# Optimization experiments

Measured on AMD Instinct MI355X. Metric: run time of the kernel, lower is better.

The kernel has to match this reference:

```python
import jax, jax.numpy as jnp
from jax import lax

D_MODEL = 1024
BATCH = 8
SEQ = 4096
DEPTH = 2
DEC_BATCH = 32
DEC_SEQ = 32
PAST_LEN = 2048

CHUNK = 64
Q_BLOCK = 128
MIX_WIDTH = D_MODEL
FOX_HEADS = 8
FOX_HEAD_DIM = MIX_WIDTH // 2 // FOX_HEADS
FOX_WIDTH = FOX_HEADS * FOX_HEAD_DIM
MLA_HEADS = 4
MLA_NOPE_DIM = 128
MLA_ROPE_DIM = 64
MLA_V_DIM = MIX_WIDTH // 2 // MLA_HEADS
MLA_WIDTH = MLA_HEADS * MLA_V_DIM
MLA_Q_RANK = 256
MLA_KV_RANK = 128
ROPE_THETA = 10000.0
N_MEM = 256
X_HEADS = 4
X_HEAD_DIM = D_MODEL // X_HEADS
D_FF = 4 * D_MODEL
EPS = 1e-6
FORGET_BIAS = 2.0
IN_SPLITS = [FOX_WIDTH, 2 * FOX_WIDTH, 3 * FOX_WIDTH, 3 * FOX_WIDTH + FOX_HEADS,
             3 * FOX_WIDTH + FOX_HEADS + MLA_Q_RANK,
             3 * FOX_WIDTH + FOX_HEADS + MLA_Q_RANK + MLA_KV_RANK]
IN_COLS = 3 * FOX_WIDTH + FOX_HEADS + MLA_Q_RANK + MLA_KV_RANK + MLA_ROPE_DIM


def rmsnorm(x, g):
    xf = x.astype(jnp.float32)
    y = xf * lax.rsqrt(jnp.mean(jnp.square(xf), axis=-1, keepdims=True) + EPS)
    return (y * g.astype(jnp.float32)).astype(x.dtype)


def rope(x, pos):
    half = x.shape[-1] // 2
    inv = ROPE_THETA ** (-jnp.arange(half, dtype=jnp.float32) / half)
    ang = pos.astype(jnp.float32)[:, None] * inv[None, :]
    shape = (1, x.shape[1]) + (1,) * (x.ndim - 3) + (half,)
    cos = jnp.cos(ang).reshape(shape)
    sin = jnp.sin(ang).reshape(shape)
    xf = x.astype(jnp.float32)
    x1, x2 = xf[..., :half], xf[..., half:]
    return jnp.concatenate([x1 * cos - x2 * sin, x2 * cos + x1 * sin], axis=-1).astype(x.dtype)


def attend(q, k, v, q_pos, k_pos, mask_kind, f_q=None, f_k=None):
    scale = q.shape[-1] ** -0.5
    s = jnp.einsum("bqhd,bkhd->bhqk", q, k).astype(jnp.float32) * scale
    if f_q is not None:
        s = s + (jnp.swapaxes(f_q, 1, 2)[:, :, :, None] - jnp.swapaxes(f_k, 1, 2)[:, :, None, :])
    if mask_kind == "frame":
        allowed = k_pos[None, :] <= q_pos[:, None]
    else:
        allowed = (k_pos[None, :] // CHUNK) <= (q_pos[:, None] // CHUNK)
    s = jnp.where(allowed[None, None], s, -jnp.inf)
    p = jax.nn.softmax(s, axis=-1)
    return jnp.einsum("bhqk,bkhd->bqhd", p.astype(v.dtype), v)


def sweep_attention(q, k, v, q_pos, k_pos, mask_kind, f_q=None, f_k=None):
    b, sq, h, _ = q.shape
    if sq % Q_BLOCK != 0:
        return attend(q, k, v, q_pos, k_pos, mask_kind, f_q, f_k)
    nb = sq // Q_BLOCK

    def to_blocks(a):
        return jnp.moveaxis(a.reshape((b, nb, Q_BLOCK) + a.shape[2:]), 1, 0)

    qb = to_blocks(q)
    pb = q_pos.reshape(nb, Q_BLOCK)
    if f_q is None:
        out = lax.map(lambda a: attend(a[0], k, v, a[1], k_pos, mask_kind), (qb, pb))
    else:
        out = lax.map(lambda a: attend(a[0], k, v, a[1], k_pos, mask_kind, a[2], f_k),
                      (qb, pb, to_blocks(f_q)))
    return jnp.moveaxis(out, 0, 1).reshape(b, sq, h, v.shape[-1])


def memory_kv(mem, g, w_mk, w_mv):
    b, n, _ = mem.shape
    m = rmsnorm(mem, g)
    return ((m @ w_mk).reshape(b, n, X_HEADS, X_HEAD_DIM),
            (m @ w_mv).reshape(b, n, X_HEADS, X_HEAD_DIM))


def cross_attention(h, mk, mv, w_xq, w_xo):
    b, s, _ = h.shape
    q = (h @ w_xq).reshape(b, s, X_HEADS, X_HEAD_DIM)
    sc = jnp.einsum("bqhd,bkhd->bhqk", q, mk).astype(jnp.float32) * (X_HEAD_DIM ** -0.5)
    p = jax.nn.softmax(sc, axis=-1)
    o = jnp.einsum("bhqk,bkhd->bqhd", p.astype(mv.dtype), mv)
    return o.reshape(b, s, X_HEADS * X_HEAD_DIM) @ w_xo


def setup_inputs(seed: int = 0) -> dict:
    key = jax.random.key(seed)
    ks = jax.random.split(key, 28)
    f32 = jnp.float32

    def nrm(i, shape, scale=1.0):
        return jax.random.normal(ks[i], shape, f32) * scale

    def gain(i, shape):
        return 1.0 + 0.1 * nrm(i, shape)

    return {
        "x_prompt": nrm(0, (BATCH, SEQ, D_MODEL)),
        "x_sample": nrm(1, (DEC_BATCH, DEC_SEQ, D_MODEL)),
        "mem_prompt": nrm(2, (BATCH, N_MEM, D_MODEL)),
        "cache_fox_k": nrm(3, (DEPTH, DEC_BATCH, PAST_LEN, FOX_HEADS, FOX_HEAD_DIM)),
        "cache_fox_v": nrm(4, (DEPTH, DEC_BATCH, PAST_LEN, FOX_HEADS, FOX_HEAD_DIM)),
        "cache_fox_logf": jax.nn.log_sigmoid(FORGET_BIAS + nrm(5, (DEPTH, DEC_BATCH, PAST_LEN, FOX_HEADS))),
        "cache_mla_ckv": nrm(6, (DEPTH, DEC_BATCH, PAST_LEN, MLA_KV_RANK)),
        "cache_mla_krope": nrm(7, (DEPTH, DEC_BATCH, PAST_LEN, MLA_ROPE_DIM)),
        "cache_mem_k": nrm(8, (DEPTH, DEC_BATCH, N_MEM, X_HEADS, X_HEAD_DIM)),
        "cache_mem_v": nrm(9, (DEPTH, DEC_BATCH, N_MEM, X_HEADS, X_HEAD_DIM)),
        "norm_mix": gain(10, (DEPTH, D_MODEL)),
        "w_in": nrm(11, (DEPTH, D_MODEL, IN_COLS), D_MODEL ** -0.5),
        "b_forget": FORGET_BIAS + 0.1 * nrm(12, (DEPTH, FOX_HEADS)),
        "mla_q_norm": gain(13, (DEPTH, MLA_Q_RANK)),
        "w_uq": nrm(14, (DEPTH, MLA_Q_RANK, MLA_HEADS * (MLA_NOPE_DIM + MLA_ROPE_DIM)), MLA_Q_RANK ** -0.5),
        "mla_kv_norm": gain(15, (DEPTH, MLA_KV_RANK)),
        "w_ukv": nrm(16, (DEPTH, MLA_KV_RANK, MLA_HEADS * (MLA_NOPE_DIM + MLA_V_DIM)), MLA_KV_RANK ** -0.5),
        "w_out": nrm(17, (DEPTH, MIX_WIDTH, D_MODEL), MIX_WIDTH ** -0.5),
        "norm_cross": gain(18, (DEPTH, D_MODEL)),
        "norm_mem": gain(19, (DEPTH, D_MODEL)),
        "w_xq": nrm(20, (DEPTH, D_MODEL, X_HEADS * X_HEAD_DIM), D_MODEL ** -0.5),
        "w_mk": nrm(21, (DEPTH, D_MODEL, X_HEADS * X_HEAD_DIM), D_MODEL ** -0.5),
        "w_mv": nrm(22, (DEPTH, D_MODEL, X_HEADS * X_HEAD_DIM), D_MODEL ** -0.5),
        "w_xo": nrm(23, (DEPTH, X_HEADS * X_HEAD_DIM, D_MODEL), (X_HEADS * X_HEAD_DIM) ** -0.5),
        "norm_mlp": gain(24, (DEPTH, D_MODEL)),
        "w_up": nrm(25, (DEPTH, D_MODEL, D_FF), D_MODEL ** -0.5),
        "w_down": nrm(26, (DEPTH, D_FF, D_MODEL), D_FF ** -0.5),
        "norm_final": gain(27, (D_MODEL,)),
    }


def reference(x_prompt, x_sample, mem_prompt, cache_fox_k, cache_fox_v, cache_fox_logf,
              cache_mla_ckv, cache_mla_krope, cache_mem_k, cache_mem_v,
              norm_mix, w_in, b_forget, mla_q_norm, w_uq, mla_kv_norm, w_ukv, w_out,
              norm_cross, norm_mem, w_xq, w_mk, w_mv, w_xo, norm_mlp, w_up, w_down, norm_final):

    def mixers(h, pos, l, past):
        b, s, _ = h.shape
        z = h @ w_in[l]
        q_f, k_f, v_f, g_f, c_q, c_kv, k_r = jnp.split(z, IN_SPLITS, axis=-1)
        q_f = q_f.reshape(b, s, FOX_HEADS, FOX_HEAD_DIM)
        k_f = k_f.reshape(b, s, FOX_HEADS, FOX_HEAD_DIM)
        v_f = v_f.reshape(b, s, FOX_HEADS, FOX_HEAD_DIM)
        logf = jax.nn.log_sigmoid((g_f + b_forget[l]).astype(jnp.float32))
        c_kv = rmsnorm(c_kv, mla_kv_norm[l])
        k_r = rope(k_r, pos)
        rows = (k_f, v_f, logf, c_kv, k_r)
        if past is None:
            kf, vf, lf, ckv, kr, k_pos = k_f, v_f, logf, c_kv, k_r, pos
        else:
            pk, pv, plf, pckv, pkr = past
            kf = jnp.concatenate([pk, k_f], axis=1)
            vf = jnp.concatenate([pv, v_f], axis=1)
            lf = jnp.concatenate([plf.astype(jnp.float32), logf], axis=1)
            ckv = jnp.concatenate([pckv, c_kv], axis=1)
            kr = jnp.concatenate([pkr, k_r], axis=1)
            k_pos = jnp.arange(pk.shape[1] + s)
        cum = jnp.cumsum(lf, axis=1)
        fox = sweep_attention(q_f, kf, vf, pos, k_pos, "frame", cum[:, -s:], cum)
        sk = ckv.shape[1]
        q_m = (rmsnorm(c_q, mla_q_norm[l]) @ w_uq[l]).reshape(b, s, MLA_HEADS, MLA_NOPE_DIM + MLA_ROPE_DIM)
        q_m = jnp.concatenate([q_m[..., :MLA_NOPE_DIM], rope(q_m[..., MLA_NOPE_DIM:], pos)], axis=-1)
        kv = (ckv @ w_ukv[l]).reshape(b, sk, MLA_HEADS, MLA_NOPE_DIM + MLA_V_DIM)
        k_m = jnp.concatenate([kv[..., :MLA_NOPE_DIM],
                               jnp.broadcast_to(kr[:, :, None, :], (b, sk, MLA_HEADS, MLA_ROPE_DIM))], axis=-1)
        mla = sweep_attention(q_m, k_m, kv[..., MLA_NOPE_DIM:], pos, k_pos, "chunk")
        mixed = jnp.concatenate([fox.reshape(b, s, FOX_WIDTH), mla.reshape(b, s, MLA_WIDTH)], axis=-1)
        return mixed @ w_out[l], rows

    def layer(x, pos, l, past, mk, mv):
        mix, rows = mixers(rmsnorm(x, norm_mix[l]), pos, l, past)
        x = x + mix
        x = x + cross_attention(rmsnorm(x, norm_cross[l]), mk, mv, w_xq[l], w_xo[l])
        hm = rmsnorm(x, norm_mlp[l])
        x = x + jnp.square(jax.nn.relu(hm @ w_up[l])) @ w_down[l]
        return x, rows

    pos_p = jnp.arange(x_prompt.shape[1])
    pos_s = cache_fox_k.shape[2] + jnp.arange(x_sample.shape[1])
    xp, xs = x_prompt, x_sample
    rows_p, rows_s, mk_p, mv_p = [], [], [], []
    for l in range(DEPTH):
        mk, mv = memory_kv(mem_prompt, norm_mem[l], w_mk[l], w_mv[l])
        xp, rp = layer(xp, pos_p, l, None, mk, mv)
        past = (cache_fox_k[l], cache_fox_v[l], cache_fox_logf[l], cache_mla_ckv[l], cache_mla_krope[l])
        xs, rs = layer(xs, pos_s, l, past, cache_mem_k[l], cache_mem_v[l])
        rows_p.append(rp)
        rows_s.append(rs)
        mk_p.append(mk)
        mv_p.append(mv)

    def stack(rows, i):
        return jnp.stack([r[i] for r in rows])

    y_prompt = rmsnorm(xp, norm_final)
    y_sample = rmsnorm(xs, norm_final)
    return (y_prompt, y_sample,
            stack(rows_p, 0), stack(rows_p, 1), stack(rows_p, 2), stack(rows_p, 3), stack(rows_p, 4),
            jnp.stack(mk_p), jnp.stack(mv_p),
            stack(rows_s, 0), stack(rows_s, 1), stack(rows_s, 2), stack(rows_s, 3), stack(rows_s, 4))
```

## Files before the change

kernel.hip:

```cpp
#include <hip/hip_runtime.h>
#include <hip/hip_cooperative_groups.h>
#include <stdint.h>
#include <string.h>
#include <stdio.h>
namespace cg = cooperative_groups;

#ifndef COOP
#define COOP 1
#endif

#ifndef FOX_KT
#define FOX_KT 128
#endif
#ifndef FOX_PF
#define FOX_PF true
#endif
#ifndef MLA_PF
#define MLA_PF true
#endif
#ifndef LB_MIN
#define LB_MIN 2
#endif
#ifndef BM_BIG
#define BM_BIG 256
// ... 461 lines not shown
#pragma unroll
  for (int j = 0; j < NR; j++) {
    float ss = 0.f;
#pragma unroll
    for (int i = 0; i < 4; i++) ss += v[j][i][0] * v[j][i][0] + v[j][i][1] * v[j][i][1] + v[j][i][2] * v[j][i][2] + v[j][i][3] * v[j][i][3];
    ss = wave_sum(ss);
    const float rs = rsqrtf(ss * (1.f / 1024.f) + 1e-6f);
    if (j < nvalid) {
#pragma unroll
      for (int i = 0; i < 4; i++) {
        if (F32OUT) {
          f32x4 w;
          w[0] = v[j][i][0] * rs * gg[i][0]; w[1] = v[j][i][1] * rs * gg[i][1]; w[2] = v[j][i][2] * rs * gg[i][2]; w[3] = v[j][i][3] * rs * gg[i][3];
          *(f32x4*)((float*)dbase + (size_t)j * dstride + i * 256 + lane * 4) = w;
        } else {
          u32x2 w;
          w[0] = pk2(v[j][i][0] * rs * gg[i][0], v[j][i][1] * rs * gg[i][1]);
          w[1] = pk2(v[j][i][2] * rs * gg[i][2], v[j][i][3] * rs * gg[i][3]);
          *(u32x2*)((u16*)dbase + (size_t)j * dstride + i * 256 + lane * 4) = w;
        }
      }
    }
  }
}

DI void cvt_job(const float* __restrict__ src, u16* __restrict__ dst, int nseg, size_t seglen, size_t sstride, size_t dstride, int wv) {
  const size_t upseg = seglen / 8;
  const size_t total = upseg * nseg;
  const size_t stride = (size_t)get_nblk() * NTHR;
  for (size_t u0 = (size_t)get_bid() * NTHR + get_tid(wv); u0 < total; u0 += 4 * stride) {
    f32x4 a[4], b[4];
    size_t so[4], dd[4];
#pragma unroll
    for (int q = 0; q < 4; q++) {
      const size_t u = u0 + q * stride;
      const size_t uu = u < total ? u : u0;
      const size_t sg = uu / upseg, off = (uu - sg * upseg) * 8;
      so[q] = sg * sstride + off; dd[q] = sg * dstride + off;
      a[q] = *(const f32x4*)(src + so[q]);
      b[q] = *(const f32x4*)(src + so[q] + 4);
    }
#pragma unroll
    for (int q = 0; q < 4; q++) {
      if (u0 + q * stride < total) {
        u32x4 w;
        w[0] = pk2(a[q][0], a[q][1]); w[1] = pk2(a[q][2], a[q][3]); w[2] = pk2(b[q][0], b[q][1]); w[3] = pk2(b[q][2], b[q][3]);
        *(u32x4*)(dst + dd[q]) = w;
      }
    }
  }
}

DI void transpose_job(const float* __restrict__ src, u16* __restrict__ dst, int K, int N, int Npad, int& rot, char* smem, int wv) {
  float* tile = (float*)smem;
  const int tk = K / 64, tn = Npad / 64, ntiles = tk * tn;
  const int G = get_nblk();
  const int tid = get_tid(wv);
  for (int t = (get_bid() + G - (rot % G)) % G; t < ntiles; t += G) {
    const int k0 = (t % tk) * 64, n0 = (t / tk) * 64;
    float v[8];
#pragma unroll
    for (int i = 0; i < 8; i++) {
      const int k = i * 8 + (tid >> 6), n = tid & 63;
      v[i] = (n0 + n < N) ? src[(size_t)(k0 + k) * N + n0 + n] : 0.f;
    }
    __syncthreads();
#pragma unroll
    for (int i = 0; i < 8; i++) {
      const int k = i * 8 + (tid >> 6), n = tid & 63;
      tile[k * 65 + n] = v[i];
    }
    __syncthreads();
#pragma unroll
    for (int i = 0; i < 4; i++) {
      const int n = i * 16 + (tid >> 5), k = (tid & 31) * 2;
      *(unsigned*)(dst + (size_t)(n0 + n) * K + k0 + k) = pk2(tile[k * 65 + n], tile[(k + 1) * 65 + n]);
    }
  }
  rot += ntiles;
}

DI u16* wt_ptr(const Params& P, int l, size_t eoff) { return (u16*)(P.ws + WS_WT) + (size_t)l * WE_LAYER + eoff; }

DI void phase_prep(const Params& P, char* smem) {
  const int tid = get_tid(P.wv), lane = tid & 63;
  const int gw = get_bid() * NWV + (tid >> 6), nw = get_nblk() * NWV;
  int rot = 0;
  for (int l = 0; l < NL; l++) {
    transpose_job(P.in[11] + (size_t)l * 1024 * INC, wt_ptr(P, l, WE_IN), 1024, INC, INP, rot, smem, P.wv);
    transpose_job(P.in[14] + (size_t)l * 256 * 768, wt_ptr(P, l, WE_UQ), 256, 768, 768, rot, smem, P.wv);
    transpose_job(P.in[16] + (size_t)l * 128 * 1024, wt_ptr(P, l, WE_UKV), 128, 1024, 1024, rot, smem, P.wv);
    transpose_job(P.in[17] + (size_t)l * 1024 * 1024, wt_ptr(P, l, WE_OUT), 1024, 1024, 1024, rot, smem, P.wv);
    transpose_job(P.in[20] + (size_t)l * 1024 * 1024, wt_ptr(P, l, WE_XQ), 1024, 1024, 1024, rot, smem, P.wv);
    transpose_job(P.in[21] + (size_t)l * 1024 * 1024, wt_ptr(P, l, WE_MKV), 1024, 1024, 1024, rot, smem, P.wv);
    transpose_job(P.in[22] + (size_t)l * 1024 * 1024, wt_ptr(P, l, WE_MKV) + (size_t)1024 * 1024, 1024, 1024, 1024, rot, smem, P.wv);
    transpose_job(P.in[23] + (size_t)l * 1024 * 1024, wt_ptr(P, l, WE_XO), 1024, 1024, 1024, rot, smem, P.wv);
    transpose_job(P.in[25] + (size_t)l * 1024 * 4096, wt_ptr(P, l, WE_UP), 1024, 4096, 4096, rot, smem, P.wv);
    transpose_job(P.in[26] + (size_t)l * 4096 * 1024, wt_ptr(P, l, WE_DN), 4096, 1024, 1024, rot, smem, P.wv);
  }
  {
    f32x2* rt = (f32x2*)(P.ws + WS_ROPE);
    for (int i = get_bid() * NTHR + tid; i < 4096 * 32; i += get_nblk() * NTHR) {
      const int pos = i >> 5, j = i & 31;
      const float inv = powf(10000.f, -(float)j / 32.f);
      const float ang = (float)pos * inv;
      f32x2 cs; cs[0] = cosf(ang); cs[1] = sinf(ang);
      rt[i] = cs;
    }
  }
  for (int l = 0; l < NL; l++) {
    const size_t seg = (size_t)DB * NMEM * 1024;
    cvt_job(P.in[8] + l * seg, (u16*)(P.ws + WS_MEMK) + ((size_t)l * MB + NB) * NMEM * 1024, 1, seg, 0, 0, P.wv);
    cvt_job(P.in[9] + l * seg, (u16*)(P.ws + WS_MEMV) + ((size_t)l * MB + NB) * NMEM * 1024, 1, seg, 0, 0, P.wv);
  }
  for (int rr = gw; rr < NL * NB * NMEM; rr += nw) {
    const int l = rr / (NB * NMEM), row = rr % (NB * NMEM);
    rms_rows<1, false>(P.in[2] + (size_t)row * 1024, 0, 1, P.in[19] + l * 1024, (u16*)(P.ws + WS_HMEM) + (size_t)rr * 1024, 0, lane);
  }
  {
    const size_t n4 = (size_t)TT * 256;
    const size_t np4 = (size_t)TP * 256;
    const size_t stride = (size_t)get_nblk() * NTHR;
    for (size_t i0 = (size_t)get_bid() * NTHR + tid; i0 < n4; i0 += 4 * stride) {
      f32x4 v[4];
#pragma unroll
      for (int q = 0; q < 4; q++) {
        const size_t i = i0 + q * stride;
        const size_t ii = i < n4 ? i : i0;
        v[q] = (ii < np4) ? *(const f32x4*)(P.in[0] + ii * 4) : *(const f32x4*)(P.in[1] + (ii - np4) * 4);
      }
#pragma unroll
      for (int q = 0; q < 4; q++) {
        const size_t i = i0 + q * stride;
        if (i < n4) *(f32x4*)(P.out + i * 4) = v[q];
      }
    }
  }
}

DI void phase_norm(const Params& P, const float* g, int cache_layer) {
  const int tid = get_tid(P.wv), lane = tid & 63;
  const int gw = get_bid() * NWV + (tid >> 6), nw = get_nblk() * NWV;
  u16* h = (u16*)(P.ws + WS_ACTA);
  for (int row = gw; row < TT; row += 4 * nw) {
    const int nv = (TT - row + nw - 1) / nw;
    rms_rows<4, false>(P.out + (size_t)row * 1024, (size_t)nw * 1024, nv < 4 ? nv : 4, g, h + (size_t)row * 1024, (size_t)nw * 1024, lane);
  }
  if (cache_layer >= 0) {
    const int l = cache_layer;
    cvt_job(P.in[3] + (size_t)l * DB * PAST * 512, (u16*)(P.ws + WS_FOXK) + (size_t)TP * 512, DB, (size_t)PAST * 512, (size_t)PAST * 512, (size_t)SKS * 512, P.wv);
    cvt_job(P.in[4] + (size_t)l * DB * PAST * 512, (u16*)(P.ws + WS_FOXV) + (size_t)TP * 512, DB, (size_t)PAST * 512, (size_t)PAST * 512, (size_t)SKS * 512, P.wv);
    cvt_job(P.in[6] + (size_t)l * DB * PAST * 128, (u16*)(P.ws + WS_CKV) + (size_t)TP * 128, DB, (size_t)PAST * 128, (size_t)PAST * 128, (size_t)SKS * 128, P.wv);
    cvt_job(P.in[7] + (size_t)l * DB * PAST * 64, (u16*)(P.ws + WS_KROPE) + (size_t)TP * 64, DB, (size_t)PAST * 64, (size_t)PAST * 64, (size_t)SKS * 64, P.wv);
  }
}

DI void phase_final(const Params& P) {
  const int tid = get_tid(P.wv), lane = tid & 63;
  const int gw = get_bid() * NWV + (tid >> 6), nw = get_nblk() * NWV;
  const float* g = P.in[27];
  for (int row = gw; row < TT; row += 4 * nw) {
    const int nv = (TT - row + nw - 1) / nw;
    rms_rows<4, true>(P.out + (size_t)row * 1024, (size_t)nw * 1024, nv < 4 ? nv : 4, g, P.out + (size_t)row * 1024, (size_t)nw * 1024, lane);
  }
}

DI void phase_post(const Params& P, int l, char* smem) {
  const int tid = get_tid(P.wv), lane = tid & 63;
  const int gw = get_bid() * NWV + (tid >> 6), nw = get_nblk() * NWV;
  const float* zc = (const float*)(P.ws + WS_ZC);
  u16* cqn = (u16*)(P.ws + WS_CQN);
  u16* ckv = (u16*)(P.ws + WS_CKV);
  u16* krp = (u16*)(P.ws + WS_KROPE);
  const f32x2* rt = (const f32x2*)(P.ws + WS_ROPE);
  const float* gq = P.in[13] + l * 256;
  const float* gkv = P.in[15] + l * 128;
  for (int tok0 = gw; tok0 < TT; tok0 += 4 * nw) {
    f32x4 vq[4]; f32x2 vk[4]; float vr[4];
#pragma unroll
    for (int j = 0; j < 4; j++) {
      const int tk = tok0 + j * nw;
      const float* z = zc + (size_t)(tk < TT ? tk : tok0) * 448;
      vq[j] = *(const f32x4*)(z + lane * 4);
      vk[j] = *(const f32x2*)(z + 256 + lane * 2);
      vr[j] = z[384 + lane];
    }
    const f32x4 ggq = *(const f32x4*)(gq + lane * 4);
    const f32x2 ggk = *(const f32x2*)(gkv + lane * 2);
#pragma unroll
    for (int j = 0; j < 4; j++) {
      const int tok = tok0 + j * nw;
      if (tok >= TT) break;
      const bool isp = tok < TP;
      const size_t orow = isp ? ((size_t)l * TP + tok) : ((size_t)l * TS + (tok - TP));
      const int kr = tok_krow(tok);
      {
        const f32x4 v = vq[j];
        const float ss = wave_sum(v[0] * v[0] + v[1] * v[1] + v[2] * v[2] + v[3] * v[3]);
        const float rs = rsqrtf(ss * (1.f / 256.f) + 1e-6f);
        u32x2 w;
        w[0] = pk2(v[0] * rs * ggq[0], v[1] * rs * ggq[1]);
        w[1] = pk2(v[2] * rs * ggq[2], v[3] * rs * ggq[3]);
        *(u32x2*)(cqn + (size_t)tok * 256 + lane * 4) = w;
      }
      {
        const f32x2 v = vk[j];
        const float ss = wave_sum(v[0] * v[0] + v[1] * v[1]);
        const float rs = rsqrtf(ss * (1.f / 128.f) + 1e-6f);
        f32x2 o; o[0] = v[0] * rs * ggk[0]; o[1] = v[1] * rs * ggk[1];
        *(f32x2*)(P.out + (isp ? O_CKP : O_CKS) + orow * 128 + lane * 2) = o;
        *(unsigned*)(ckv + (size_t)kr * 128 + lane * 2) = pk2(o[0], o[1]);
      }
      {
        const float x = vr[j];
        const float y = __shfl_xor(x, 32);
        const f32x2 cs = rt[tok_pos(tok) * 32 + (lane & 31)];
        const float o = (lane < 32) ? (x * cs[0] - y * cs[1]) : (x * cs[0] + y * cs[1]);
        P.out[(isp ? O_KRP : O_KRS) + orow * 64 + lane] = o;
        krp[(size_t)kr * 64 + lane] = f2bf(o);
      }
    }
  }
  float* cum = (float*)(P.ws + WS_CUM);
  float* wtot = (float*)smem;
  const int wave = tid >> 6;
  for (int it = get_bid(); it < NB + DB; it += get_nblk()) {
    const bool isp = it < NB;
    const int b = isp ? it : it - NB;
    const int ppt = isp ? 16 : 9;
    const int npos = isp ? SEQ : SKS;
    const float* srcA; const float* srcB; int nA;
    size_t krow0;
    if (isp) { srcA = P.out + O_FLP + ((size_t)l * TP + (size_t)b * SEQ) * 8; srcB = srcA; nA = SEQ; krow0 = (size_t)b * SEQ; }
    else {
      srcA = P.in[5] + ((size_t)l * DB + b) * PAST * 8;
      srcB = P.out + O_FLS + ((size_t)l * TS + (size_t)b * DS) * 8 - (size_t)PAST * 8;
      nA = PAST; krow0 = (size_t)TP + (size_t)b * SKS;
    }
    const int p0 = tid * ppt;
    f32x4 va[16], vb[16];
#pragma unroll
    for (int j = 0; j < 16; j++) {
      const int p = p0 + j;
      f32x4 z = {0.f, 0.f, 0.f, 0.f};
      va[j] = z; vb[j] = z;
      if (j < ppt && p < npos) {
        const float* s = (p < nA ? srcA : srcB) + (size_t)p * 8;
        va[j] = *(const f32x4*)s; vb[j] = *(const f32x4*)(s + 4);
      }
    }
#pragma unroll
    for (int j = 1; j < 16; j++) { va[j] += va[j - 1]; vb[j] += vb[j - 1]; }
    f32x4 ta = va[15], tb = vb[15];
#pragma unroll
    for (int d = 1; d < 64; d <<= 1) {
#pragma unroll
      for (int e = 0; e < 4; e++) {
        const float ua = __shfl_up(ta[e], d), ub = __shfl_up(tb[e], d);
        if (lane >= d) { ta[e] += ua; tb[e] += ub; }
      }
    }
    __syncthreads();
    if (lane == 63) { *(f32x4*)(wtot + wave * 8) = ta; *(f32x4*)(wtot + wave * 8 + 4) = tb; }
    __syncthreads();
    f32x4 pa = ta - va[15], pb = tb - vb[15];
    for (int w2 = 0; w2 < wave; w2++) { pa += *(const f32x4*)(wtot + w2 * 8); pb += *(const f32x4*)(wtot + w2 * 8 + 4); }
#pragma unroll
    for (int j = 0; j < 16; j++) {
      const int p = p0 + j;
      if (j < ppt && p < npos) {
        float* d = cum + (krow0 + p) * 8;
        *(f32x4*)d = va[j] + pa; *(f32x4*)(d + 4) = vb[j] + pb;
      }
    }
  }
}

template <int EPI>
DI void gemm_phase(const Params& P, int l, const u16* __restrict__ A, int lda, const u16* __restrict__ Bt, int ldb, int K, int M, int N,
                   char* smem, int& rot) {
  constexpr int MI = 4;
  constexpr int STAGE = 32768;
  constexpr int NSLOT = SMEM_BYTES / STAGE;
  constexpr int DEPTH = NSLOT - 1;
  constexpr int GPS = 4;
  static_assert(NSLOT == 4, "ring waits are written for 4 slots");
  const int tid = get_tid(P.wv), wave = tid >> 6, lane = tid & 63, r = lane & 31, h = lane >> 5;
  const int wm = wave >> 2, wn = wave & 3;
  const int TM = M >> 8, TN = N >> 8;
  const int ntiles = TM * TN;
  const int G = get_nblk();
  const int bid = get_bid();
  const bool xmap = (G == 256);
  int t0, tstep;
  if (xmap) {
    const int nun = (ntiles + 31) >> 5;
    const int xs = (bid + 8 - (rot & 7)) & 7;
    t0 = xs * 32 + (bid >> 3); tstep = 256;
    rot += nun;
  } else {
    t0 = (bid + G - (rot % G)) % G; tstep = G;
    rot += ntiles;
  }
  if (t0 >= ntiles) return;
  const int lrow = tid >> 2, lc = tid & 3;
  const int pc = (lc ^ ((tid >> 4) & 3)) * 8;
  const int nk = K >> 5;
  const int sw = (r >> 2) & 3;
  const int xo0 = ((0 + h) ^ sw) * 16, xo1 = ((2 + h) ^ sw) * 16;
  const int aro = (wm * 128 + r) * 64, bro = 16384 + (wn * 64 + r) * 64;
  auto tile_of = [&](int t, int& m0, int& n0) { const int mt = t / TN; m0 = mt << 8; n0 = (t - mt * TN) << 8; };
  auto issue = [&](int m0, int n0, int ks, int slot) {
    const u16* ag = A + (size_t)(m0 + lrow) * lda + pc + ks * 32;
    const u16* bg = Bt + (size_t)(n0 + lrow) * ldb + pc + ks * 32;
    char* dst = smem + slot * STAGE + tid * 16;
#pragma unroll
    for (int i = 0; i < 2; i++)
      __builtin_amdgcn_global_load_lds((const unsigned*)(ag + (size_t)i * 128 * lda), (__attribute__((address_space(3))) unsigned*)(dst + i * 8192), 16, 0, 0);
#pragma unroll
    for (int i = 0; i < 2; i++)
      __builtin_amdgcn_global_load_lds((const unsigned*)(bg + (size_t)i * 128 * ldb), (__attribute__((address_space(3))) unsigned*)(dst + 16384 + i * 8192), 16, 0, 0);
  };
  int t = t0, m0, n0;
  tile_of(t, m0, n0);
  int ti = t0, ki = 0, mi0 = m0, ni0 = n0;
  bool idone = false;
  int pend = 0;
  unsigned g = 0;
  asm volatile("s_waitcnt vmcnt(0) lgkmcnt(0)" ::: "memory");
  __builtin_amdgcn_s_barrier();
#pragma unroll 1
  for (int s = 0; s < DEPTH; s++) {
    if (!idone) {
      issue(mi0, ni0, ki, (g + pend) % NSLOT);
      pend++;
      if (++ki == nk) { ki = 0; ti += tstep; if (ti < ntiles) tile_of(ti, mi0, ni0); else idone = true; }
    }
  }
  while (true) {
    f32x16 acc[MI][2];
#pragma unroll
    for (int a = 0; a < MI; a++)
#pragma unroll
      for (int b = 0; b < 2; b++)
#pragma unroll
        for (int i = 0; i < 16; i++) acc[a][b][i] = 0.f;
    s16x8 a2[MI], b2, b3;
    {
      const s16x8 z = {0, 0, 0, 0, 0, 0, 0, 0};
#pragma unroll
      for (int i = 0; i < MI; i++) a2[i] = z;
      b2 = z; b3 = z;
    }
#pragma unroll 1
    for (int kt = 0; kt < nk; kt++) {
      if (pend >= 3) asm volatile("s_waitcnt vmcnt(%0)" ::"n"(2 * GPS) : "memory");
      else if (pend == 2) asm volatile("s_waitcnt vmcnt(%0)" ::"n"(GPS) : "memory");
      else asm volatile("s_waitcnt vmcnt(0)" ::: "memory");
      asm volatile("s_waitcnt lgkmcnt(0)" ::: "memory");
      __builtin_amdgcn_s_barrier();
      if (!idone) {
        issue(mi0, ni0, ki, (g + pend) % NSLOT);
        if (++ki == nk) { ki = 0; ti += tstep; if (ti < ntiles) tile_of(ti, mi0, ni0); else idone = true; }
      } else {
        pend--;
      }
      const char* sb = smem + (g % NSLOT) * STAGE;
      g++;
      s16x8 a[MI];
#pragma unroll
      for (int i = 0; i < MI; i++) a[i] = *(const s16x8*)(sb + aro + i * 32 * 64 + xo0);
      const s16x8 b0 = *(const s16x8*)(sb + bro + xo0);
      const s16x8 b1 = *(const s16x8*)(sb + bro + 32 * 64 + xo0);
      if (kt > 0) {
#pragma unroll
        for (int i = 0; i < MI; i++) { acc[i][0] = mfma(a2[i], b2, acc[i][0]); acc[i][1] = mfma(a2[i], b3, acc[i][1]); }
      }
#pragma unroll
      for (int i = 0; i < MI; i++) a2[i] = *(const s16x8*)(sb + aro + i * 32 * 64 + xo1);
      b2 = *(const s16x8*)(sb + bro + xo1);
      b3 = *(const s16x8*)(sb + bro + 32 * 64 + xo1);
#pragma unroll
      for (int i = 0; i < MI; i++) { acc[i][0] = mfma(a[i], b0, acc[i][0]); acc[i][1] = mfma(a[i], b1, acc[i][1]); }
    }
#pragma unroll
    for (int i = 0; i < MI; i++) { acc[i][0] = mfma(a2[i], b2, acc[i][0]); acc[i][1] = mfma(a2[i], b3, acc[i][1]); }
    epilogue<EPI, MI>(P, l, acc, m0 + wm * 128, n0 + wn * 64, r, h);
    t += tstep;
    if (t >= ntiles) break;
    tile_of(t, m0, n0);
  }
  asm volatile("s_waitcnt vmcnt(0) lgkmcnt(0)" ::: "memory");
}

DI void phase_attn(const Params& P, int l, char* smem) {
  const u16* qf = (const u16*)(P.ws + WS_QF);
  const u16* fk = (const u16*)(P.ws + WS_FOXK);
  const u16* fv = (const u16*)(P.ws + WS_FOXV);
  const float* cum = (const float*)(P.ws + WS_CUM);
  const u16* qm = (const u16*)(P.ws + WS_R1 + R1_QM);
  const u16* kv = (const u16*)(P.ws + WS_R1 + R1_KV);
  const u16* krp = (const u16*)(P.ws + WS_KROPE);
  u16* mixed = (u16*)(P.ws + WS_ACTA);
  constexpr float LOG2E = 1.4426950408889634f;
  const int total = 384 + 16 * 96;
  for (int t = get_bid(); t < total; t += get_nblk()) {
    bool isfox, issample; int b, hd, qb = 0;
    if (t < 256) { isfox = true; issample = true; b = t >> 3; hd = t & 7; }
    else if (t < 384) { isfox = false; issample = true; const int u = t - 256; b = u >> 2; hd = u & 3; }
    else {
      const int u = t - 384; const int grp = u / 96; int w = u % 96; qb = 15 - grp; issample = false;
      if (w < 32) { isfox = false; b = w >> 2; hd = w & 3; }
      else { w -= 32; isfox = true; b = w >> 3; hd = w & 7; }
    }
    AttnJob J;
    J.wv = P.wv;
    size_t tok0, krow0;
    if (issample) { tok0 = (size_t)TP + (size_t)b * DS; krow0 = (size_t)TP + (size_t)b * SKS; J.nq = DS; J.Sk = SKS; J.qpos0 = PAST; }
    else { tok0 = (size_t)b * SEQ + (size_t)qb * 256; krow0 = (size_t)b * SEQ; J.nq = 256; J.Sk = SEQ; J.qpos0 = qb * 256; }
    if (isfox) {
      J.Q = qf + tok0 * 512 + hd * 64; J.ldq = 512;
      J.K1 = fk + krow0 * 512 + hd * 64; J.ldk1 = 512; J.K2 = J.K1; J.ldk2 = 512;
      J.V = fv + krow0 * 512 + hd * 64; J.ldv = 512;
      J.O = mixed + tok0 * 1024 + hd * 64; J.ldo = 1024;
      J.cq = cum + (krow0 + (size_t)J.qpos0) * 8 + hd;
      J.ck = cum + krow0 * 8 + hd;
      J.scale_log2 = 0.125f * LOG2E;
      attn_block<64, 64, 64, MASK_FRAME, true, FOX_PF, 512, 512, 512, 512, 1024, FOX_KT>(J, smem);
    } else {
      J.Q = qm + tok0 * 768 + hd * 192; J.ldq = 768;
      J.K1 = kv + krow0 * 1024 + hd * 256; J.ldk1 = 1024;
      J.K2 = krp + krow0 * 64; J.ldk2 = 64;
      J.V = kv + krow0 * 1024 + hd * 256 + 128; J.ldv = 1024;
      J.O = mixed + tok0 * 1024 + 512 + hd * 128; J.ldo = 1024;
      J.cq = nullptr; J.ck = nullptr;
      J.scale_log2 = 0.07216878364870322f * LOG2E;
      attn_block<192, 128, 128, MASK_CHUNK, false, MLA_PF, 768, 1024, 64, 1024, 1024, 64>(J, smem);
    }
  }
}

DI void phase_cross(const Params& P, int l, char* smem) {
  const u16* xq = (const u16*)(P.ws + WS_R1 + R1_XQ);
  const u16* mk = (const u16*)(P.ws + WS_MEMK) + (size_t)l * MB * NMEM * 1024;
  const u16* mv = (const u16*)(P.ws + WS_MEMV) + (size_t)l * MB * NMEM * 1024;
  u16* xo = (u16*)(P.ws + WS_ACTA);
  constexpr float LOG2E = 1.4426950408889634f;
  const int nsamp = DB * 4 * 2;
  const int total = nsamp + 128 * 4 * 2;
  for (int t = get_bid(); t < total; t += get_nblk()) {
    AttnJob J;
    J.wv = P.wv;
    size_t tok0; int mb, hd, half;
    if (t < nsamp) { const int b = t >> 3; hd = (t >> 1) & 3; half = t & 1; tok0 = (size_t)TP + (size_t)b * DS; mb = NB + b; J.nq = DS; }
    else { const int u = t - nsamp; const int qbk = u >> 3; hd = (u >> 1) & 3; half = u & 1; tok0 = (size_t)qbk * 256; mb = qbk >> 4; J.nq = 256; }
    J.Sk = NMEM; J.qpos0 = 0;
    J.Q = xq + tok0 * 1024 + hd * 256; J.ldq = 1024;
    J.K1 = mk + (size_t)mb * NMEM * 1024 + hd * 256; J.ldk1 = 1024; J.K2 = J.K1; J.ldk2 = 1024;
    J.V = mv + (size_t)mb * NMEM * 1024 + hd * 256 + half * 128; J.ldv = 1024;
    J.O = xo + tok0 * 1024 + hd * 256 + half * 128; J.ldo = 1024;
    J.cq = nullptr; J.ck = nullptr;
    J.scale_log2 = 0.0625f * LOG2E;
    attn_block<256, 256, 128, MASK_NONE, false, false, 1024, 1024, 1024, 1024, 1024, 64>(J, smem);
  }
}

#define XB_TMO      128
#define XB_XCNT(j)  (256  + 64 * (j))
#define XB_XSUB(j)  (1280 + 64 * (j))
#define XB_XGEN(j)  (2304 + 64 * (j))
#define XB_TOP      3328
#define XB_TOPGEN   3392
#define XCD_BAR_WORDS 3456
#define XB_SPIN_CAP (1u << 20)
DI unsigned xb_ld(unsigned* p) { return __hip_atomic_load(p, __ATOMIC_RELAXED, __HIP_MEMORY_SCOPE_AGENT); }
DI unsigned xb_add(unsigned* p, unsigned v) { return __hip_atomic_fetch_add(p, v, __ATOMIC_RELAXED, __HIP_MEMORY_SCOPE_AGENT); }
DI unsigned xb_xcc_id() { return (unsigned)__builtin_amdgcn_s_getreg((3 << 11) | 20) & 0xFu; }
#define XB_SPIN(cond, bar) do { unsigned _sp = 0; while (cond) { __builtin_amdgcn_s_sleep(1); \
    if ((++_sp & 255u) == 0u) { if (xb_ld(&(bar)[XB_TMO])) break; if (_sp > XB_SPIN_CAP) { atomicAdd(&(bar)[XB_TMO], 1u); break; } } } } while (0)
DI void xb_census(unsigned* bar, unsigned x, unsigned& nloc, unsigned& nx) {
  const unsigned G = gridDim.x;
  unsigned sum, cnt, mine, sp = 0u;
  for (;;) {
    sum = 0u; cnt = 0u; mine = 0u;
#pragma unroll
    for (unsigned j = 0; j < 16; ++j) { const unsigned c = xb_ld(&bar[XB_XCNT(j)]); sum += c; cnt += (c > 0u) ? 1u : 0u; mine = (j == x) ? c : mine; }
    if (sum == G) break;
    __builtin_amdgcn_s_sleep(1);
    if ((++sp & 255u) == 0u) { if (xb_ld(&bar[XB_TMO])) break; if (sp > XB_SPIN_CAP) { atomicAdd(&bar[XB_TMO], 1u); break; } }
  }
  nloc = mine > 0u ? mine : 1u; nx = cnt > 0u ? cnt : 1u;
}
DI void xcd_barrier(unsigned* bar, unsigned x, unsigned nloc, unsigned nx, int wv) {
  asm volatile("s_waitcnt vmcnt(0)" ::: "memory");
  __syncthreads();
  if (wv == 0 && lane_id() == 0) {
    __builtin_amdgcn_s_waitcnt(0);
    const unsigned old = xb_add(&bar[XB_XSUB(x)], 1u);
    const unsigned gen = old / nloc;
    if (old + 1u == (gen + 1u) * nloc) {
      __builtin_amdgcn_fence(__ATOMIC_RELEASE, "agent");
      asm volatile("s_waitcnt vmcnt(0)" ::: "memory");
      const unsigned og = xb_add(&bar[XB_TOP], 1u);
      const unsigned tg = og / nx;
      if (og + 1u == (tg + 1u) * nx) xb_add(&bar[XB_TOPGEN], 1u);
      else XB_SPIN(xb_ld(&bar[XB_TOPGEN]) == tg, bar);
      __builtin_amdgcn_fence(__ATOMIC_ACQUIRE, "agent");
      xb_add(&bar[XB_XGEN(x)], 1u);
      asm volatile("s_waitcnt vmcnt(0)" ::: "memory");
    } else {
      XB_SPIN(xb_ld(&bar[XB_XGEN(x)]) == gen, bar);
      __builtin_amdgcn_fence(__ATOMIC_ACQUIRE, "agent");
      asm volatile("s_waitcnt vmcnt(0)" ::: "memory");
    }
  }
  __syncthreads();
}

constexpr int NPHASE = 2 + 13 * NL;

DI void run_phase(const Params& P, int ph, char* smem, bool dup = false) {
  if (ph == 0) { phase_prep(P, smem); return; }
  if (ph == NPHASE - 1) { phase_final(P); return; }
  const int l = (ph - 1) / 13, k = (ph - 1) % 13;
  char* ws = P.ws;
  const u16* actA = (const u16*)(ws + WS_ACTA);
  int rot = 0;
  switch (k) {
    case 0: phase_norm(P, P.in[10] + l * 1024, l); break;
    case 1:
      gemm_phase<EPI_IN>(P, l, actA, 1024, wt_ptr(P, l, WE_IN), 1024, 1024, TT, INP, smem, rot);
      if (l == 0) {
        for (int l2 = 0; l2 < NL; l2++)
          gemm_phase<EPI_MEM>(P, l2, (const u16*)(ws + WS_HMEM) + (size_t)l2 * NB * NMEM * 1024, 1024, wt_ptr(P, l2, WE_MKV), 1024, 1024,
                              NB * NMEM, 2048, smem, rot);
      }
      break;
    case 2: phase_post(P, l, smem); break;
    case 3:
      gemm_phase<EPI_KV>(P, l, (const u16*)(ws + WS_CKV), 128, wt_ptr(P, l, WE_UKV), 128, 128, KROWS, 1024, smem, rot);
      gemm_phase<EPI_UQ>(P, l, (const u16*)(ws + WS_CQN), 256, wt_ptr(P, l, WE_UQ), 256, 256, TT, 768, smem, rot);
      break;
    case 4: phase_attn(P, l, smem); break;
    case 5: if (dup) gemm_phase<EPI_RESID0>(P, l, actA, 1024, wt_ptr(P, l, WE_OUT), 1024, 1024, TT, 1024, smem, rot); else gemm_phase<EPI_RESID>(P, l, actA, 1024, wt_ptr(P, l, WE_OUT), 1024, 1024, TT, 1024, smem, rot); break;
    case 6: phase_norm(P, P.in[18] + l * 1024, -1); break;
    case 7: gemm_phase<EPI_XQ>(P, l, actA, 1024, wt_ptr(P, l, WE_XQ), 1024, 1024, TT, 1024, smem, rot); break;
    case 8: phase_cross(P, l, smem); break;
    case 9: if (dup) gemm_phase<EPI_RESID0>(P, l, actA, 1024, wt_ptr(P, l, WE_XO), 1024, 1024, TT, 1024, smem, rot); else gemm_phase<EPI_RESID>(P, l, actA, 1024, wt_ptr(P, l, WE_XO), 1024, 1024, TT, 1024, smem, rot); break;
    case 10: phase_norm(P, P.in[24] + l * 1024, -1); break;
    case 11: gemm_phase<EPI_UP>(P, l, actA, 1024, wt_ptr(P, l, WE_UP), 1024, 1024, TT, DFF, smem, rot); break;
    case 12: if (dup) gemm_phase<EPI_RESID0>(P, l, (const u16*)(ws + WS_R1 + R1_U), DFF, wt_ptr(P, l, WE_DN), DFF, DFF, TT, 1024, smem, rot); else gemm_phase<EPI_RESID>(P, l, (const u16*)(ws + WS_R1 + R1_U), DFF, wt_ptr(P, l, WE_DN), DFF, DFF, TT, 1024, smem, rot); break;
  }
}

__global__ void __launch_bounds__(NTHR) mega(Params P, int ph_lo, int ph_hi) {
  extern __shared__ __attribute__((aligned(16))) char smem[];
  cg::grid_group grid = cg::this_grid();
  if (ph_hi > 4096) grid.sync();
  unsigned* bar = (unsigned*)(P.ws + WS_BAR);
  const unsigned xb_x = xb_xcc_id();
  unsigned xb_nloc = 1u, xb_nx = 1u;
  if (threadIdx.x == 0) { (void)xb_add(&bar[XB_XCNT(xb_x)], 1u); xb_census(bar, xb_x, xb_nloc, xb_nx); }
  xb_nloc = __builtin_amdgcn_readfirstlane(xb_nloc);
  xb_nx = __builtin_amdgcn_readfirstlane(xb_nx);
  unsigned xb_pack = xb_nloc | (xb_nx << 16) | (xb_x << 24) | ((unsigned)__builtin_amdgcn_readfirstlane(threadIdx.x >> 6) << 28);
  asm volatile("" : "+s"(xb_pack));
  for (int ph = ph_lo; ph < ph_hi; ph++) {
    Params Q = P;
    unsigned pk = xb_pack;
    asm volatile("" : "+s"(Q.out), "+s"(Q.ws), "+s"(pk));
    Q.wv = (int)(pk >> 28);
    run_phase(Q, ph, smem);
    if (ph + 1 < ph_hi) {
      unsigned pk2 = xb_pack;
      asm volatile("" : "+s"(pk2));
      xcd_barrier((unsigned*)(Q.ws + WS_BAR), (pk2 >> 24) & 0xfu, pk2 & 0xffffu, (pk2 >> 16) & 0xffu, (int)(pk2 >> 28));
    }
  }
}

extern "C" void kernel_launch(void* const* d_in, const int* in_sizes, int n_in, void* d_out, int out_size, void* d_ws,
                              size_t ws_size, hipStream_t stream) {
  static int grid_blocks = 0;
  if (!grid_blocks) {
    int dev = 0, cus = 0, per_cu = 0;
    hipGetDevice(&dev);
    hipDeviceGetAttribute(&cus, hipDeviceAttributeMultiprocessorCount, dev);
    hipFuncSetAttribute((const void*)mega, hipFuncAttributeMaxDynamicSharedMemorySize, SMEM_BYTES);
    hipOccupancyMaxActiveBlocksPerMultiprocessor(&per_cu, mega, NTHR, SMEM_BYTES);
    per_cu = 1;
    grid_blocks = cus * per_cu;
  }
  if (n_in != 28 || (size_t)out_size != O_END || ws_size < WS_END) {
    fprintf(stderr, "kernel_launch: shape/ws mismatch n_in %d out %d (want %zu) ws %zu (want %zu)\n", n_in, out_size, (size_t)O_END, ws_size, (size_t)WS_END);
    return;
  }
  Params p;
  memset(&p, 0, sizeof(p));
  for (int i = 0; i < 28; i++) p.in[i] = (const float*)d_in[i];
  p.out = (float*)d_out;
  p.ws = (char*)d_ws;
  hipMemsetAsync((char*)d_ws + WS_BAR, 0, XCD_BAR_WORDS * 4, stream);
  int lo = 0, hi = NPHASE;
  void* args[] = {&p, &lo, &hi};
  hipError_t e = hipLaunchCooperativeKernel((void*)mega, dim3(grid_blocks), dim3(NTHR), args, SMEM_BYTES, stream);
  if (e != hipSuccess) fprintf(stderr, "cooperative launch failed: %s (grid %d)\n", hipGetErrorString(e), grid_blocks);
}
```

Baseline: 5.983 ms.

## Add split-K work partitioning for residual-epilogue GEMMs on the 256-block grid

For GEMMs with a residual-add epilogue and four N tiles, the M-by-K work is split into equal contiguous K-step ranges, and each of the 256 blocks takes one range within a fixed N tile. Tile boundaries inside a range emit partial epilogues, and the loader prefetch walks the same ranges. The aim is to balance load when there are few output tiles relative to blocks, such as small sample-batch GEMMs. Correctness depends on the residual epilogue accumulating partial sums safely, for example with atomics. The change also adds extra epilogue passes and read-modify-write traffic on the output.

```diff
diff --git a/kernel.hip b/kernel.hip
--- a/kernel.hip
+++ b/kernel.hip
@@ -787,10 +787,16 @@
     t0 = (bid + G - (rot % G)) % G; tstep = G;
     rot += ntiles;
   }
-  if (t0 >= ntiles) return;
+  const int nk = K >> 5;
+  constexpr bool SPLITK = (EPI == EPI_RESID || EPI == EPI_RESID0);
+  const bool sk = SPLITK && xmap && (TN == 4) && (((TM * nk) & 63) == 0);
+  const int skS = (TM * nk) >> 6;
+  const int sknt = (bid >> 3) & 3;
+  const int p_begin = sk ? ((bid & 7) * 8 + (bid >> 5)) * skS : t0;
+  const int p_end = sk ? p_begin + skS : ntiles;
+  if (p_begin >= p_end) return;
   const int lrow = tid >> 2, lc = tid & 3;
   const int pc = (lc ^ ((tid >> 4) & 3)) * 8;
-  const int nk = K >> 5;
   const int sw = (r >> 2) & 3;
   const int xo0 = ((0 + h) ^ sw) * 16, xo1 = ((2 + h) ^ sw) * 16;
   const int aro = (wm * 128 + r) * 64, bro = 16384 + (wn * 64 + r) * 64;
@@ -806,9 +812,13 @@
     for (int i = 0; i < 2; i++)
       __builtin_amdgcn_global_load_lds((const unsigned*)(bg + (size_t)i * 128 * ldb), (__attribute__((address_space(3))) unsigned*)(dst + 16384 + i * 8192), 16, 0, 0);
   };
-  int t = t0, m0, n0;
-  tile_of(t, m0, n0);
-  int ti = t0, ki = 0, mi0 = m0, ni0 = n0;
+  auto unit_at = [&](int p, int& m0, int& n0, int& kb, int& nkk) {
+    if (sk) { const int mt = p / nk; kb = p - mt * nk; const int rem = p_end - p; nkk = (nk - kb) < rem ? (nk - kb) : rem; m0 = mt << 8; n0 = sknt << 8; }
+    else { tile_of(p, m0, n0); kb = 0; nkk = nk; }
+  };
+  int t = p_begin, m0, n0, kb, nkk;
+  unit_at(t, m0, n0, kb, nkk);
+  int ti = p_begin, ki = 0, mi0 = m0, ni0 = n0, kbi = kb, nki = nkk;
   bool idone = false;
   int pend = 0;
   unsigned g = 0;
@@ -817,9 +827,9 @@
 #pragma unroll 1
   for (int s = 0; s < DEPTH; s++) {
     if (!idone) {
-      issue(mi0, ni0, ki, (g + pend) % NSLOT);
+      issue(mi0, ni0, kbi + ki, (g + pend) % NSLOT);
       pend++;
-      if (++ki == nk) { ki = 0; ti += tstep; if (ti < ntiles) tile_of(ti, mi0, ni0); else idone = true; }
+      if (++ki == nki) { ki = 0; ti = sk ? ti + nki : ti + tstep; if (ti < p_end) unit_at(ti, mi0, ni0, kbi, nki); else idone = true; }
     }
   }
   while (true) {
@@ -838,15 +848,15 @@
       b2 = z; b3 = z;
     }
 #pragma unroll 1
-    for (int kt = 0; kt < nk; kt++) {
+    for (int kt = 0; kt < nkk; kt++) {
       if (pend >= 3) asm volatile("s_waitcnt vmcnt(%0)" ::"n"(2 * GPS) : "memory");
       else if (pend == 2) asm volatile("s_waitcnt vmcnt(%0)" ::"n"(GPS) : "memory");
       else asm volatile("s_waitcnt vmcnt(0)" ::: "memory");
       asm volatile("s_waitcnt lgkmcnt(0)" ::: "memory");
       __builtin_amdgcn_s_barrier();
       if (!idone) {
-        issue(mi0, ni0, ki, (g + pend) % NSLOT);
-        if (++ki == nk) { ki = 0; ti += tstep; if (ti < ntiles) tile_of(ti, mi0, ni0); else idone = true; }
+        issue(mi0, ni0, kbi + ki, (g + pend) % NSLOT);
+        if (++ki == nki) { ki = 0; ti = sk ? ti + nki : ti + tstep; if (ti < p_end) unit_at(ti, mi0, ni0, kbi, nki); else idone = true; }
       } else {
         pend--;
       }
@@ -871,9 +881,9 @@
 #pragma unroll
     for (int i = 0; i < MI; i++) { acc[i][0] = mfma(a2[i], b2, acc[i][0]); acc[i][1] = mfma(a2[i], b3, acc[i][1]); }
     epilogue<EPI, MI>(P, l, acc, m0 + wm * 128, n0 + wn * 64, r, h);
-    t += tstep;
-    if (t >= ntiles) break;
-    tile_of(t, m0, n0);
+    t = sk ? t + nkk : t + tstep;
+    if (t >= p_end) break;
+    unit_at(t, m0, n0, kb, nkk);
   }
   asm volatile("s_waitcnt vmcnt(0) lgkmcnt(0)" ::: "memory");
 }
```

New measurement: 5.657 ms. 5.4% less time.
